# Kernel optimization log

Hardware: AMD Instinct MI355X
Metric: run time of the kernel (lower is better)

## Reference

```python
import jax
import jax.numpy as jnp
from jax import lax

D_MODEL = 1024
BATCH = 4
SEQ = 8192
DEPTH = 2

GRID_W = 64
CTX_LEN = 256
N_GROUPS = 4
GROUP_W = D_MODEL // N_GROUPS
MIX_W = N_GROUPS * GROUP_W

GLA_HEADS = 4
GLA_DK = GROUP_W // (2 * GLA_HEADS)
GLA_DV = GROUP_W // GLA_HEADS
GLA_RANK = 16
GLA_GATE_NORMALIZER = 16.0
GLA_LOG_DECAY_MIN = -1.0
GLA_CHUNK = 64

POOL_WINDOWS = (2, 4, 8, 16)
POOL_CH = GROUP_W // len(POOL_WINDOWS)

SGU_CHUNK = 128
SGU_HEADS = 4
SGU_HD = GROUP_W // SGU_HEADS

CONV_WIDTH = 31
FFN_HIDDEN = 2816
FFN_CONV = 3

GLA_QK = GLA_HEADS * GLA_DK
COLS_A = 2 * GLA_QK + 2 * GROUP_W + 2 * GLA_RANK
COLS_B = GROUP_W
COLS_C = 2 * GROUP_W
COLS_D = 2 * GROUP_W
IN_COLS = COLS_A + COLS_B + COLS_C + COLS_D
MIX_SPLITS = (COLS_A, COLS_A + COLS_B, COLS_A + COLS_B + COLS_C)
GLA_SPLITS = (GLA_QK, 2 * GLA_QK, 2 * GLA_QK + GROUP_W, 2 * GLA_QK + 2 * GROUP_W,
              2 * GLA_QK + 2 * GROUP_W + GLA_RANK)

ALPHA = (2 * DEPTH) ** 0.25
BETA = (8 * DEPTH) ** -0.25
EPS = 1e-6


def _norm(x):
    x32 = x.astype(jnp.float32)
    mu = jnp.mean(x32, axis=-1, keepdims=True)
    var = jnp.mean(jnp.square(x32 - mu), axis=-1, keepdims=True)
    return ((x32 - mu) * lax.rsqrt(var + EPS)).astype(x.dtype)


def layer_norm(x, w, b):
    return _norm(x) * w + b


def modulate(x, shift, scale):
    return _norm(x) * (1 + scale) + shift


def split_heads(t, h):
    b, l, _ = t.shape
    return t.reshape(b, l, h, -1).transpose(0, 2, 1, 3)


def merge_heads(t):
    b, h, l, d = t.shape
    return t.transpose(0, 2, 1, 3).reshape(b, l, h * d)


def _to_chunks(t):
    b, h, l, d = t.shape
    return t.reshape(b, h, l // GLA_CHUNK, GLA_CHUNK, d)


def gla_chunk_summaries(k, v, g):
    cum = jnp.cumsum(g, axis=3)
    cum_last = cum[:, :, :, -1, :]
    k_dec = k * jnp.exp(cum_last[:, :, :, None, :] - cum)
    kv = jnp.einsum('bhncd,bhnce->bhnde', k_dec, v)
    return cum, kv, jnp.exp(cum_last)


def gla_chunk_states(kv, decay, s0):
    def step(s, inp):
        kv_n, dec_n = inp
        return dec_n[..., None] * s + kv_n, s
    s_fin, s_start = lax.scan(step, s0, (jnp.moveaxis(kv, 2, 0), jnp.moveaxis(decay, 2, 0)))
    return jnp.moveaxis(s_start, 0, 2), s_fin


def gla_scan(q, k, v, g, s0):
    b, h, l, dv = v.shape
    q, k, v, g = (_to_chunks(t) for t in (q, k, v, g))
    cum, kv, decay = gla_chunk_summaries(k, v, g)
    s_start, s_fin = gla_chunk_states(kv, decay, s0)
    q_in = q * jnp.exp(cum)
    k_in = k * jnp.exp(-cum)
    tri = jnp.tril(jnp.ones((GLA_CHUNK, GLA_CHUNK), dtype=bool))
    a = jnp.where(tri, jnp.einsum('bhncd,bhnsd->bhncs', q_in, k_in), 0.0)
    o = jnp.einsum('bhncs,bhnse->bhnce', a, v) + jnp.einsum('bhncd,bhnde->bhnce', q_in, s_start)
    return o.reshape(b, h, l, dv), s_fin


def gla_final_state(k, v, g, s0):
    _, kv, decay = gla_chunk_summaries(_to_chunks(k), _to_chunks(v), _to_chunks(g))
    _, s_fin = gla_chunk_states(kv, decay, s0)
    return s_fin


def gla_log_decay(z_low, w_up, b_up):
    logit = z_low @ w_up + b_up
    return jnp.maximum(jax.nn.log_sigmoid(logit) / GLA_GATE_NORMALIZER, GLA_LOG_DECAY_MIN)


def gla_mixer(za_lat, za_ctx, w_gate, b_gate, norm_w, with_ctx_out):
    def prep(za):
        q, k, v, r, low_f, low_b = jnp.split(za.astype(jnp.float32), GLA_SPLITS, axis=-1)
        q = split_heads(q, GLA_HEADS) * GLA_DK ** -0.5
        k = split_heads(k, GLA_HEADS)
        v = split_heads(v, GLA_HEADS)
        g_f = split_heads(gla_log_decay(low_f, w_gate[0], b_gate[0]), GLA_HEADS)
        g_b = split_heads(gla_log_decay(low_b, w_gate[1], b_gate[1]), GLA_HEADS)
        return q, k, v, r, g_f, g_b

    def readout(o, r, dtype):
        o = o * lax.rsqrt(jnp.mean(jnp.square(o), axis=-1, keepdims=True) + EPS)
        return (merge_heads(o) * norm_w * jax.nn.silu(r)).astype(dtype)

    flip = lambda t: jnp.flip(t, axis=2)
    s0 = jnp.zeros((za_ctx.shape[0], GLA_HEADS, GLA_DK, GLA_DV), jnp.float32)
    qc, kc, vc, rc, gfc, gbc = prep(za_ctx)
    if with_ctx_out:
        oc_f, s_f = gla_scan(qc, kc, vc, gfc, s0)
        oc_b, s_b = gla_scan(flip(qc), flip(kc), flip(vc), flip(gbc), s0)
        y_ctx = readout(oc_f + flip(oc_b), rc, za_ctx.dtype)
    else:
        s_f = gla_final_state(kc, vc, gfc, s0)
        s_b = gla_final_state(flip(kc), flip(vc), flip(gbc), s0)
        y_ctx = None
    q, k, v, r, g_f, g_b = prep(za_lat)
    o_f, _ = gla_scan(q, k, v, g_f, s_f)
    o_b, _ = gla_scan(flip(q), flip(k), flip(v), flip(g_b), s_b)
    return readout(o_f + flip(o_b), r, za_lat.dtype), y_ctx


def pool_mixer(zb, pool_w, pool_scale):
    b, l, _ = zb.shape
    x32 = zb.astype(jnp.float32)
    cs = jnp.concatenate([jnp.zeros((b, 1, GROUP_W), jnp.float32), jnp.cumsum(x32, axis=1)], axis=1)
    t = jnp.arange(l)
    outs = []
    for gi, w in enumerate(POOL_WINDOWS):
        lo = jnp.clip(t - w // 2, 0, l)
        hi = jnp.clip(t + w - w // 2, 0, l)
        sl = slice(gi * POOL_CH, (gi + 1) * POOL_CH)
        mean = (cs[:, hi, sl] - cs[:, lo, sl]) / (hi - lo).astype(jnp.float32)[None, :, None]
        outs.append(mean - x32[:, :, sl])
    y = jnp.stack(outs, axis=2).astype(zb.dtype)
    y = jnp.einsum('blgc,gcd->blgd', y, pool_w).reshape(b, l, GROUP_W)
    return y * pool_scale


def sgu_mixer(zc, sgu_w, sgu_b, ln_w, ln_b):
    z = jax.nn.gelu(zc)
    u, v = jnp.split(z, 2, axis=-1)
    v = layer_norm(v, ln_w, ln_b)
    b, l, _ = v.shape
    vh = v.reshape(b, l // SGU_CHUNK, SGU_CHUNK, SGU_HEADS, SGU_HD)
    s = jnp.einsum('hts,bnshd->bnthd', sgu_w, vh) + sgu_b.T[:, :, None]
    return u * s.reshape(b, l, GROUP_W)


def conv_module(zd, conv_w, conv_b, ln_w, ln_b):
    a, g = jnp.split(zd, 2, axis=-1)
    y = a * jax.nn.sigmoid(g)
    y = lax.conv_general_dilated(y, conv_w[:, None, :], window_strides=(1,),
                                 padding=[(CONV_WIDTH // 2, CONV_WIDTH // 2)],
                                 dimension_numbers=('NWC', 'WIO', 'NWC'),
                                 feature_group_count=GROUP_W) + conv_b
    return jax.nn.silu(layer_norm(y, ln_w, ln_b))


def conv_ffn(h, w_up, conv_w, w_down, rows, width):
    b, l, _ = h.shape
    u = (h @ w_up).reshape(b, rows, width, 2 * FFN_HIDDEN)
    u = lax.conv_general_dilated(u, conv_w[:, :, None, :], window_strides=(1, 1), padding='SAME',
                                 dimension_numbers=('NHWC', 'HWIO', 'NHWC'),
                                 feature_group_count=2 * FFN_HIDDEN)
    a, g = jnp.split(u.reshape(b, l, 2 * FFN_HIDDEN), 2, axis=-1)
    return (jax.nn.silu(g) * a) @ w_down


def token_mixer(h_lat, h_ctx, w_in, gla_w_gate, gla_b_gate, gla_norm_w, pool_w, pool_scale,
                sgu_w, sgu_b, sgu_ln_w, sgu_ln_b, cm_conv_w, cm_conv_b, cm_ln_w, cm_ln_b, w_out,
                with_ctx_out):
    def other_groups(z):
        _, zb, zc, zd = jnp.split(z, MIX_SPLITS, axis=-1)
        return [pool_mixer(zb, pool_w, pool_scale),
                sgu_mixer(zc, sgu_w, sgu_b, sgu_ln_w, sgu_ln_b),
                conv_module(zd, cm_conv_w, cm_conv_b, cm_ln_w, cm_ln_b)]
    z_lat = h_lat @ w_in
    z_ctx = h_ctx @ (w_in if with_ctx_out else w_in[:, :COLS_A])
    ya_lat, ya_ctx = gla_mixer(z_lat[..., :COLS_A], z_ctx[..., :COLS_A],
                               gla_w_gate, gla_b_gate, gla_norm_w, with_ctx_out)
    y_lat = jnp.concatenate([ya_lat] + other_groups(z_lat), axis=-1) @ w_out
    y_ctx = (jnp.concatenate([ya_ctx] + other_groups(z_ctx), axis=-1) @ w_out) if with_ctx_out else None
    return y_lat, y_ctx


def setup_inputs(seed: int = 0) -> dict:
    key = jax.random.key(seed)
    ks = jax.random.split(key, 26)

    def nrm(k, shape, scale):
        return jax.random.normal(k, shape, jnp.float32) * scale

    return {
        'x': nrm(ks[0], (BATCH, SEQ, D_MODEL), 1.0),
        'c': nrm(ks[1], (BATCH, D_MODEL), 1.0),
        'ctx': nrm(ks[2], (BATCH, CTX_LEN, D_MODEL), 1.0),
        'c_ctx': nrm(ks[3], (D_MODEL,), 1.0),
        'w_mod': nrm(ks[4], (DEPTH, D_MODEL, 6 * D_MODEL), 0.5 * D_MODEL ** -0.5),
        'b_mod': nrm(ks[5], (DEPTH, 6 * D_MODEL), 0.02),
        'w_in': nrm(ks[6], (DEPTH, D_MODEL, IN_COLS), D_MODEL ** -0.5),
        'gla_w_gate': nrm(ks[7], (DEPTH, 2, GLA_RANK, GLA_QK), GLA_RANK ** -0.5),
        'gla_b_gate': nrm(ks[8], (DEPTH, 2, GLA_QK), 0.02),
        'gla_norm_w': 1.0 + nrm(ks[9], (DEPTH, GROUP_W), 0.02),
        'pool_w': nrm(ks[10], (DEPTH, len(POOL_WINDOWS), POOL_CH, POOL_CH), POOL_CH ** -0.5),
        'pool_scale': 1.0 + nrm(ks[11], (DEPTH, GROUP_W), 0.02),
        'sgu_w': nrm(ks[12], (DEPTH, SGU_HEADS, SGU_CHUNK, SGU_CHUNK), SGU_CHUNK ** -0.5),
        'sgu_b': 1.0 + nrm(ks[13], (DEPTH, SGU_HEADS, SGU_CHUNK), 0.02),
        'sgu_ln_w': 1.0 + nrm(ks[14], (DEPTH, GROUP_W), 0.02),
        'sgu_ln_b': nrm(ks[15], (DEPTH, GROUP_W), 0.02),
        'cm_conv_w': nrm(ks[16], (DEPTH, CONV_WIDTH, GROUP_W), CONV_WIDTH ** -0.5),
        'cm_conv_b': nrm(ks[17], (DEPTH, GROUP_W), 0.02),
        'cm_ln_w': 1.0 + nrm(ks[18], (DEPTH, GROUP_W), 0.02),
        'cm_ln_b': nrm(ks[19], (DEPTH, GROUP_W), 0.02),
        'w_out': nrm(ks[20], (DEPTH, MIX_W, D_MODEL), BETA * MIX_W ** -0.5),
        'ffn_w_up': nrm(ks[21], (DEPTH, D_MODEL, 2 * FFN_HIDDEN), D_MODEL ** -0.5),
        'ffn_conv_w': nrm(ks[22], (DEPTH, FFN_CONV, FFN_CONV, 2 * FFN_HIDDEN), 1.0 / FFN_CONV),
        'ffn_w_down': nrm(ks[23], (DEPTH, FFN_HIDDEN, D_MODEL), BETA * FFN_HIDDEN ** -0.5),
        'post_ln_w': 1.0 + nrm(ks[24], (DEPTH, 2, D_MODEL), 0.02),
        'post_ln_b': nrm(ks[25], (DEPTH, 2, D_MODEL), 0.02),
    }


def reference(x, c, ctx, c_ctx, w_mod, b_mod, w_in, gla_w_gate, gla_b_gate, gla_norm_w,
              pool_w, pool_scale, sgu_w, sgu_b, sgu_ln_w, sgu_ln_b, cm_conv_w, cm_conv_b,
              cm_ln_w, cm_ln_b, w_out, ffn_w_up, ffn_conv_w, ffn_w_down, post_ln_w, post_ln_b):
    rows = x.shape[1] // GRID_W
    ctx_len = ctx.shape[1]
    sc = jax.nn.silu(c)
    sc_ctx = jax.nn.silu(c_ctx)
# ... rest of the reference not shown
```

## Files before the change

### kernel.hip

```cpp
#include <hip/hip_runtime.h>
#include <hip/hip_cooperative_groups.h>
#include <cstdio>
#include <cstdint>
namespace cg = cooperative_groups;

#ifndef PROBE_REP
#define PROBE_REP 0
#define PROBE_PH -1
#define PROBE_PH2 -1
#endif
#ifndef MK_COOP
#define MK_COOP 1
#endif

#define DEVI __device__ __forceinline__
#define LAS __attribute__((address_space(3)))
typedef unsigned short bf16_t;
typedef short bf16x8 __attribute__((ext_vector_type(8)));
typedef float f32x4 __attribute__((ext_vector_type(4)));
typedef float f32x2 __attribute__((ext_vector_type(2)));
typedef unsigned u32x4 __attribute__((ext_vector_type(4)));
typedef unsigned u32x2 __attribute__((ext_vector_type(2)));

constexpr int DM = 1024, SEQ = 8192, CTXL = 256, NLAT = 32768, NCTX = 1024, ROWS = 33792;
constexpr int ZP = 2304;
constexpr int ZQ = 0, ZK = 128, ZV = 256, ZR = 512, ZLF = 768, ZB = 800, ZCU = 1056, ZCV = 1312, ZDA = 1568, ZDG = 1824;
constexpr int FH = 2816, UPITCH = 1280;
constexpr float ALPHA = 1.41421356237f, EPS = 1e-6f;
constexpr int LDS_BYTES = 160 * 1024;
constexpr int NCHUNK64 = 528;

constexpr size_t OFF_CTL = 0;
constexpr size_t OFF_MODS = 4096;
constexpr size_t OFF_SGUW = OFF_MODS + 2ull * 5 * 6144 * 4;
constexpr size_t OFF_POOLW = OFF_SGUW + 2ull * 4 * 128 * 128 * 2;
constexpr size_t OFF_WIN = OFF_POOLW + 2ull * 4 * 64 * 64 * 2;
constexpr size_t OFF_WOUT = OFF_WIN + 2ull * 2304 * 1024 * 2;
constexpr size_t OFF_WUP = OFF_WOUT + 2ull * 1024 * 1024 * 2;
constexpr size_t OFF_WDN = OFF_WUP + 2ull * 5632 * 1024 * 2;
constexpr size_t OFF_X = OFF_WDN + 2ull * 1024 * 2816 * 2;
constexpr size_t OFF_H = OFF_X + (size_t)ROWS * 1024 * 4;
constexpr size_t OFF_R1 = OFF_H + (size_t)ROWS * 1024 * 2;
constexpr size_t OFF_Z = OFF_R1;
constexpr size_t OFF_ST = OFF_Z + (size_t)ROWS * ZP * 2;
constexpr size_t OFF_DEC = OFF_ST + (size_t)NCHUNK64 * 8 * 2048 * 4;
constexpr size_t OFF_U = OFF_R1;
constexpr size_t OFF_ACT = OFF_U + (size_t)ROWS * UPITCH * 2;
constexpr size_t WS_END = OFF_ACT + (size_t)ROWS * FH * 2;
static_assert(WS_END <= 536870912ull, "workspace map exceeds the guaranteed 4 x largest-tensor size");
static_assert(OFF_DEC + (size_t)NCHUNK64 * 8 * 32 * 4 <= WS_END, "mixer scratch must fit");

struct Params {
    const float *x, *c, *ctx, *c_ctx, *w_mod, *b_mod, *w_in, *gla_w_gate, *gla_b_gate, *gla_norm_w, *pool_w, *pool_scale, *sgu_w, *sgu_b,
        *sgu_ln_w, *sgu_ln_b, *cm_conv_w, *cm_conv_b, *cm_ln_w, *cm_ln_b, *w_out, *ffn_w_up, *ffn_conv_w, *ffn_w_down, *post_ln_w, *post_ln_b;
    float* out; unsigned char* ws;
    int wave, pad_;
};

DEVI float bf2f(unsigned v) { return __uint_as_float(v << 16); }
DEVI float bflo(unsigned v) { return __uint_as_float(v << 16); }
DEVI float bfhi(unsigned v) { return __uint_as_float(v & 0xffff0000u); }
DEVI unsigned cvt_pk_bf16(float lo, float hi) { unsigned r; asm volatile("v_cvt_pk_bf16_f32 %0, %1, %2" : "=v"(r) : "v"(lo), "v"(hi)); return r; }
DEVI bf16_t f2bf(float f) { return (bf16_t)(cvt_pk_bf16(f, 0.f) & 0xffffu); }
DEVI int my_lane() { int t; asm volatile("v_mbcnt_lo_u32_b32 %0, -1, 0\n\tv_mbcnt_hi_u32_b32 %0, -1, %0" : "=v"(t)); return t; }
DEVI int my_tid_w(int wave) { return (wave << 6) | my_lane(); }
DEVI float shx(float v, int o, int lane) { return __int_as_float(__builtin_amdgcn_ds_bpermute((lane ^ o) << 2, __float_as_int(v))); }
DEVI float wsum(float v, int lane) {
#pragma unroll
    for (int o = 32; o; o >>= 1) v += shx(v, o, lane);
    return v; }
DEVI float sigmoidf_(float x) { return __builtin_amdgcn_rcpf(1.0f + __expf(-x)); }
DEVI float siluf_(float x) { return x * __builtin_amdgcn_rcpf(1.0f + __expf(-x)); }
DEVI float geluf_(float x) { const float u = 0.7978845608f * (x + 0.044715f * x * x * x); return x * __builtin_amdgcn_rcpf(1.0f + __expf(-2.0f * u)); }
DEVI float logsigf_(float x) { return fminf(x, 0.f) - log1pf(__expf(-fabsf(x))); }
#define MFMA16(a, b, c) __builtin_amdgcn_mfma_f32_16x16x32_bf16((a), (b), (c), 0, 0, 0)

namespace pg8 {
constexpr int BM = 256, BK = 64, HALF = 128, HTB = HALF * BK * 2, STAGE_BYTES = 8 * HTB, NXCD = 8, WGM = 8;
DEVI int lds_byte(int r, int c) { const int st = (r >> 4) * 2 + (c >> 5), rr = r & 15, cc = c & 31, ob = rr * 64 + cc * 2; return st * 1024 + (ob ^ (((ob >> 9) & 1) << 5)); }
DEVI void stage_rc(int b, int& R, int& C) { const int st = b / 1024, sb = b % 1024, swz = sb ^ (((sb >> 9) & 1) << 5); R = (st >> 1) * 16 + swz / 64; C = (st & 1) * 32 + (swz % 64) / 2; }
DEVI int perm32(int rho) { const int n = rho >> 4, i = rho & 15; return 8 * (i >> 2) + 4 * n + (i & 3); }
struct Unit { int pm, pn; };
struct Gemm { const bf16_t* A; const bf16_t* Bt; int M, N, K; };
struct StaticOrder {
    int nM, nN, nwg, G, c;
    DEVI void init(int M, int N, int G_, int c_) { nM = M / BM; nN = N / BM; nwg = nM * nN; G = G_; c = c_; }
    DEVI bool next(int i, Unit& u) const {
        const long L = (long)i * G + c; if (L >= nwg) return false;
        int wgid = (int)L; { const int q = nwg / NXCD, r = nwg % NXCD, xcd = wgid % NXCD, off = wgid / NXCD; wgid = (xcd < r ? xcd * (q + 1) : r * (q + 1) + (xcd - r) * q) + off; }
        const int nig = WGM * nN, gid = wgid / nig, fm = gid * WGM, gsz = (nM - fm) < WGM ? (nM - fm) : WGM;
        u.pm = fm + ((wgid % nig) % gsz); u.pn = (wgid % nig) / gsz; return true;
    }
    DEVI void a_ready(const Unit&) const {}
    DEVI void done(const Unit&) const {}
};

struct EpiBf16 {
    static constexpr bool PERM = true;
    bf16_t* O; int ldc;
    DEVI void operator()(const f32x4 (&acc)[2][2][4][2], const Unit& u, int wr, int wc, int, int) const {
        const int ln = my_lane(), fr = ln & 15, fq = ln >> 4;
        const int row0 = u.pm * BM + wr * 64 + fr; const int col0 = u.pn * BM + wc * 32 + 8 * fq;
#pragma unroll
        for (int ai = 0; ai < 2; ++ai)
#pragma unroll
            for (int m = 0; m < 4; ++m) { bf16_t* rowp = O + (size_t)(row0 + ai * HALF + m * 16) * ldc + col0;
#pragma unroll
                for (int bj = 0; bj < 2; ++bj) { const f32x4 v0 = acc[ai][bj][m][0], v1 = acc[ai][bj][m][1];
                    u32x4 w; w.x = cvt_pk_bf16(v0[0], v0[1]); w.y = cvt_pk_bf16(v0[2], v0[3]); w.z = cvt_pk_bf16(v1[0], v1[1]); w.w = cvt_pk_bf16(v1[2], v1[3]);
                    *(u32x4*)(rowp + bj * HALF) = w; } }
    }
};
struct EpiRes {
    static constexpr bool PERM = true;
    float* X; const float* srcL; const float* srcC; const float* mods; int goff; int mode;
    DEVI void operator()(const f32x4 (&acc)[2][2][4][2], const Unit& u, int wr, int wc, int, int) const {
        const int ln = my_lane(), fr = ln & 15, fq = ln >> 4;
        const int rowt = u.pm * BM; const int b = rowt < NLAT ? (rowt >> 13) : 4;
        float* dst = X + (size_t)rowt * DM;
        const float* src = (mode == 0) ? (rowt < NLAT ? srcL + (size_t)rowt * DM : srcC + (size_t)(rowt - NLAT) * DM) : dst;
        const float al = (mode == 0) ? ALPHA : 1.0f;
        const int rl = wr * 64 + fr;
        const int col0 = u.pn * BM + wc * 32 + 8 * fq;
        const float* gp = mods + b * 6144 + goff + col0;
        f32x4 gv[2][2];
#pragma unroll
        for (int bj = 0; bj < 2; ++bj)
#pragma unroll
            for (int n = 0; n < 2; ++n) gv[bj][n] = *(const f32x4*)(gp + bj * HALF + n * 4);
#pragma unroll
        for (int ai = 0; ai < 2; ++ai)
#pragma unroll
            for (int m = 0; m < 4; ++m) { const size_t ro = (size_t)(rl + ai * HALF + m * 16) * DM + col0;
#pragma unroll
                for (int bj = 0; bj < 2; ++bj) { const f32x4 x0 = *(const f32x4*)(src + ro + bj * HALF), x1 = *(const f32x4*)(src + ro + bj * HALF + 4);
                    *(f32x4*)(dst + ro + bj * HALF) = al * x0 + gv[bj][0] * acc[ai][bj][m][0];
                    *(f32x4*)(dst + ro + bj * HALF + 4) = al * x1 + gv[bj][1] * acc[ai][bj][m][1]; } }
    }
};

template <class Epi, class Sched>
DEVI void gemm_phase(LAS unsigned char* lds, const Gemm g, const Sched& S, const Epi& E, int wave) {
    const int tid = my_tid_w(wave), wid = __builtin_amdgcn_readfirstlane(tid >> 6), lane = tid & 63, wr = wid >> 2, wc = wid & 3, fr = lane & 15, fq = lane >> 4;
    const int K = g.K, nt = K / BK;
    unsigned voffA[2], voffB[2];
#pragma unroll
    for (int i = 0; i < 2; ++i) { int R, C; stage_rc(tid * 16 + i * 8192, R, C); const int Rb = Epi::PERM ? ((R & ~31) + perm32(R & 31)) : R;
        voffA[i] = (unsigned)(R * K + C) * 2u; voffB[i] = (unsigned)(Rb * K + C) * 2u; }
    const size_t kstep = (size_t)(BK * 2);
    const size_t hstep = (size_t)HALF * K * 2;
    const size_t tstep = 2 * hstep;
    const unsigned ldsw = (unsigned)wid * 1024u;
    const int aoff = lds_byte(wr * 64 + fr, fq * 8), boff = lds_byte(wc * 32 + fr, fq * 8);
#define PG8_SA(b, h) (((b) * 2 + (h)) * HTB)
#define PG8_SB(b, h) ((4 + (b) * 2 + (h)) * HTB)
#define PG8_STAGE(bufoff, gbase, voff) do { _Pragma("unroll") for (int _i = 0; _i < 2; ++_i) \
        __builtin_amdgcn_global_load_lds((const unsigned*)((const char*)(gbase) + (voff)[_i]), (LAS unsigned*)(lds + (bufoff) + ldsw + _i * 8192), 16, 0, 0); } while (0)
#define PG8_LDA(dst, b, h) do { _Pragma("unroll") for (int m = 0; m < 4; ++m) _Pragma("unroll") for (int k = 0; k < 2; ++k) dst[m][k] = *(const LAS bf16x8*)(lds + PG8_SA(b, h) + aoff + m * 2048 + k * 1024); } while (0)
#define PG8_LDB(dst, b, h) do { _Pragma("unroll") for (int n = 0; n < 2; ++n) _Pragma("unroll") for (int k = 0; k < 2; ++k) dst[n][k] = *(const LAS bf16x8*)(lds + PG8_SB(b, h) + boff + n * 2048 + k * 1024); } while (0)
#define PG8_MMA(ai, bj, At, Bt) do { __builtin_amdgcn_s_setprio(1); _Pragma("unroll") for (int m = 0; m < 4; ++m) _Pragma("unroll") for (int n = 0; n < 2; ++n) _Pragma("unroll") for (int k = 0; k < 2; ++k) \
        acc[ai][bj][m][n] = __builtin_amdgcn_mfma_f32_16x16x32_bf16(Bt[n][k], At[m][k], acc[ai][bj][m][n], 0, 0, 0); __builtin_amdgcn_s_setprio(0); } while (0)
#define PG8_WAIT_V(n) asm volatile("s_waitcnt vmcnt(" #n ")" ::: "memory")
#define PG8_WAIT_L(n) asm volatile("s_waitcnt lgkmcnt(" #n ")" ::: "memory")
#define PG8_BAR __builtin_amdgcn_s_barrier()
#define PG8_SCHED __builtin_amdgcn_sched_barrier(0)
    Unit cur, nxt; int ui = 0;
    if (!S.next(0, cur)) return;
    f32x4 acc[2][2][4][2];
#pragma unroll
    for (int a = 0; a < 2; ++a)
#pragma unroll
        for (int b = 0; b < 2; ++b)
#pragma unroll
            for (int m = 0; m < 4; ++m)
#pragma unroll
                for (int n = 0; n < 2; ++n) acc[a][b][m][n] = (f32x4){0.f, 0.f, 0.f, 0.f};
    bf16x8 At[4][2], B0[2][2], B1[2][2];
    const char* cA = (const char*)g.A + (size_t)cur.pm * tstep; const char* cB = (const char*)g.Bt + (size_t)cur.pn * tstep;
    S.a_ready(cur);
    PG8_STAGE(PG8_SB(0, 0), cB, voffB); PG8_STAGE(PG8_SA(0, 0), cA, voffA); PG8_STAGE(PG8_SB(0, 1), cB + hstep, voffB); PG8_STAGE(PG8_SA(0, 1), cA + hstep, voffA);
    if (wr == 1) PG8_BAR;
    PG8_WAIT_V(4); PG8_BAR;
    PG8_STAGE(PG8_SB(1, 0), cB + kstep, voffB); PG8_STAGE(PG8_SA(1, 0), cA + kstep, voffA); PG8_STAGE(PG8_SB(1, 1), cB + hstep + kstep, voffB);
    PG8_WAIT_V(6); PG8_BAR;
    for (;;) {
        const bool has_next = S.next(ui + 1, nxt);
// ... 348 lines not shown
        for (int i = 0; i < 16; ++i) { const int t = dir ? (seg * 16 + 15 - i) : (seg * 16 + i); run += G[t * 128 + col]; loc[i] = run; }
        WG[seg * 128 + col] = run;
        __syncthreads();
        float off = 0.f;
#pragma unroll
        for (int sg = 0; sg < 4; ++sg) { const float v = WG[sg * 128 + col]; off += (dir ? (sg > seg) : (sg < seg)) ? v : 0.f; }
#pragma unroll
        for (int i = 0; i < 16; ++i) { const int t = dir ? (seg * 16 + 15 - i) : (seg * 16 + i); G[t * 128 + col] = loc[i] + off; }
    }
    __syncthreads();
}

DEVI void gla_sum_item(unsigned char* lds, const Params& p, int l, const Tile tl) {
    const int tid = my_tid_w(p.wave), wid = tid >> 6, lane = tid & 63, fr = lane & 15, fq = lane >> 4;
    const bf16_t* z = (const bf16_t*)(p.ws + OFF_Z);
    float* ST = (float*)(p.ws + OFF_ST); float* DEC = (float*)(p.ws + OFF_DEC);
    const float* G = (const float*)(lds + GL_G); bf16_t* KD = (bf16_t*)(lds + GL_KD); const bf16_t* vT = (const bf16_t*)(lds + GL_VT);
    const int cid = tl.row0 >> 6;
    gla_load_common(p.wave, lds, z, tl, p.gla_w_gate + (size_t)l * 4096, p.gla_b_gate + l * 256);
    for (int dir = 0; dir < 2; ++dir) {
        gla_gates(lds, p, l, dir);
        { const int col = tid & 127, tq = tid >> 7; const float cl = G[(dir ? 0 : 63) * 128 + col];
            bf16_t kr[16];
#pragma unroll
            for (int tt = 0; tt < 16; ++tt) kr[tt] = z[(size_t)(tl.row0 + tq * 16 + tt) * ZP + ZK + col];
            float kd[16];
#pragma unroll
            for (int tt = 0; tt < 16; ++tt) kd[tt] = bf2f(kr[tt]) * __expf(cl - G[(tq * 16 + tt) * 128 + col]);
            u32x4 w0, w1;
            w0.x = cvt_pk_bf16(kd[0], kd[1]); w0.y = cvt_pk_bf16(kd[2], kd[3]); w0.z = cvt_pk_bf16(kd[4], kd[5]); w0.w = cvt_pk_bf16(kd[6], kd[7]);
            w1.x = cvt_pk_bf16(kd[8], kd[9]); w1.y = cvt_pk_bf16(kd[10], kd[11]); w1.z = cvt_pk_bf16(kd[12], kd[13]); w1.w = cvt_pk_bf16(kd[14], kd[15]);
            *(u32x4*)(KD + col * 72 + tq * 16) = w0; *(u32x4*)(KD + col * 72 + tq * 16 + 8) = w1;
            if (tid < 128) DEC[((size_t)(cid * 4 + (col >> 5)) * 2 + dir) * 32 + (col & 31)] = __expf(cl); }
        __syncthreads();
        { const int h = wid >> 1, mt = wid & 1;
            const bf16x8 a0 = *(const bf16x8*)(KD + (h * 32 + mt * 16 + fr) * 72 + fq * 8), a1 = *(const bf16x8*)(KD + (h * 32 + mt * 16 + fr) * 72 + 32 + fq * 8);
#pragma unroll
            for (int nt = 0; nt < 4; ++nt) { const bf16x8 b0 = *(const bf16x8*)(vT + (h * 64 + nt * 16 + fr) * 72 + fq * 8), b1 = *(const bf16x8*)(vT + (h * 64 + nt * 16 + fr) * 72 + 32 + fq * 8);
                f32x4 acc = (f32x4){0.f, 0.f, 0.f, 0.f}; acc = MFMA16(b0, a0, acc); acc = MFMA16(b1, a1, acc);
                *(f32x4*)(ST + ((size_t)(cid * 4 + h) * 2 + dir) * 2048 + (mt * 16 + fr) * 64 + nt * 16 + 4 * fq) = acc; } }
        __syncthreads();
    }
}

DEVI void gla_scan_phase(const Params& p) {
    float* ST = (float*)(p.ws + OFF_ST); const float* DEC = (const float*)(p.ws + OFF_DEC);
    for (int gt = blockIdx.x * 512 + my_tid_w(p.wave); gt < 65536; gt += gridDim.x * 512) {
        const int chain = gt >> 11, e = gt & 2047; const int dir = chain & 1, h = (chain >> 1) & 3, b = chain >> 3; const int d = e >> 6;
        float S = 0.f;
        for (int s0 = 0; s0 < 132; s0 += 12) {
            float kv[12], dc[12];
#pragma unroll
            for (int j = 0; j < 12; ++j) { const int s = s0 + j; const int cid = (s < 4) ? (512 + b * 4 + (dir ? 3 - s : s)) : (b * 128 + (dir ? 131 - s : s - 4));
                const size_t slot = (size_t)(cid * 4 + h) * 2 + dir; kv[j] = ST[slot * 2048 + e]; dc[j] = DEC[slot * 32 + d]; }
#pragma unroll
            for (int j = 0; j < 12; ++j) { const int s = s0 + j; const int cid = (s < 4) ? (512 + b * 4 + (dir ? 3 - s : s)) : (b * 128 + (dir ? 131 - s : s - 4));
                const size_t slot = (size_t)(cid * 4 + h) * 2 + dir; ST[slot * 2048 + e] = S; S = dc[j] * S + kv[j]; }
        }
    }
}

DEVI void gla_out_item(unsigned char* lds, const Params& p, int l, const Tile tl) {
    const int tid = my_tid_w(p.wave), wid = tid >> 6, lane = tid & 63, fr = lane & 15, fq = lane >> 4;
    const bf16_t* z = (const bf16_t*)(p.ws + OFF_Z);
    bf16_t* ycat = (bf16_t*)(p.ws + OFF_H);
    const float* ST = (const float*)(p.ws + OFF_ST);
    const float* G = (const float*)(lds + GL_G); bf16_t* QIN = (bf16_t*)(lds + GL_QIN); bf16_t* KIN = (bf16_t*)(lds + GL_KIN); bf16_t* STT = (bf16_t*)(lds + GL_STT);
    const bf16_t* vT = (const bf16_t*)(lds + GL_VT); bf16_t* AB = (bf16_t*)(lds + GL_G) + wid * 2304;
    const int cid = tl.row0 >> 6; const int h = wid >> 1, half = wid & 1;
    gla_load_common(p.wave, lds, z, tl, p.gla_w_gate + (size_t)l * 4096, p.gla_b_gate + l * 256);
    f32x4 o[2][4];
#pragma unroll
    for (int mi = 0; mi < 2; ++mi)
#pragma unroll
        for (int nt = 0; nt < 4; ++nt) o[mi][nt] = (f32x4){0.f, 0.f, 0.f, 0.f};
    for (int dir = 0; dir < 2; ++dir) {
        gla_gates(lds, p, l, dir);
        { const int col = tid & 127, tq = tid >> 7;
#pragma unroll 1
            for (int hb = 0; hb < 2; ++hb) {
                bf16_t qr[8], kr[8]; const bf16_t* zp = z + (size_t)(tl.row0 + tq * 16 + hb * 8) * ZP + col;
#pragma unroll
                for (int tt = 0; tt < 8; ++tt) { qr[tt] = zp[(size_t)tt * ZP + ZQ]; kr[tt] = zp[(size_t)tt * ZP + ZK]; }
#pragma unroll
                for (int tt = 0; tt < 8; ++tt) { const int t = tq * 16 + hb * 8 + tt; const float cum = G[t * 128 + col];
                    const float q = bf2f(qr[tt]) * 0.17677669529663687f * __expf(cum);
                    const float k = bf2f(kr[tt]) * __expf(-cum);
                    QIN[t * 136 + col] = f2bf(q); KIN[t * 136 + col] = f2bf(k); } }
            { const int he = tid & 255, dq = tid >> 8; const float* sp = ST + ((size_t)(cid * 4 + (he >> 6)) * 2 + dir) * 2048 + (dq * 16) * 64 + (he & 63);
                float sv[16];
#pragma unroll
                for (int j = 0; j < 16; ++j) sv[j] = sp[j * 64];
                u32x4 w0, w1;
                w0.x = cvt_pk_bf16(sv[0], sv[1]); w0.y = cvt_pk_bf16(sv[2], sv[3]); w0.z = cvt_pk_bf16(sv[4], sv[5]); w0.w = cvt_pk_bf16(sv[6], sv[7]);
                w1.x = cvt_pk_bf16(sv[8], sv[9]); w1.y = cvt_pk_bf16(sv[10], sv[11]); w1.z = cvt_pk_bf16(sv[12], sv[13]); w1.w = cvt_pk_bf16(sv[14], sv[15]);
                *(u32x4*)(STT + he * 40 + dq * 16) = w0; *(u32x4*)(STT + he * 40 + dq * 16 + 8) = w1; } }
        __syncthreads();
#pragma unroll
        for (int mi = 0; mi < 2; ++mi) { const int t = (half * 2 + mi) * 16 + fr; const bf16x8 qa = *(const bf16x8*)(QIN + t * 136 + h * 32 + fq * 8);
#pragma unroll
            for (int st = 0; st < 4; ++st) { const bf16x8 kb = *(const bf16x8*)(KIN + (st * 16 + fr) * 136 + h * 32 + fq * 8);
                f32x4 acc = (f32x4){0.f, 0.f, 0.f, 0.f}; acc = MFMA16(kb, qa, acc);
                const int s0 = st * 16 + 4 * fq;
#pragma unroll
                for (int j = 0; j < 4; ++j) { const int s = s0 + j; const bool keep = dir ? (s >= t) : (s <= t); acc[j] = keep ? acc[j] : 0.f; }
                u32x2 w; w.x = cvt_pk_bf16(acc[0], acc[1]); w.y = cvt_pk_bf16(acc[2], acc[3]);
                *(u32x2*)(AB + (mi * 16 + fr) * 72 + s0) = w; } }
        __syncthreads();
#pragma unroll
        for (int mi = 0; mi < 2; ++mi) { const int t = (half * 2 + mi) * 16 + fr;
            const bf16x8 aa0 = *(const bf16x8*)(AB + (mi * 16 + fr) * 72 + fq * 8), aa1 = *(const bf16x8*)(AB + (mi * 16 + fr) * 72 + 32 + fq * 8);
            const bf16x8 qa = *(const bf16x8*)(QIN + t * 136 + h * 32 + fq * 8);
#pragma unroll
            for (int nt = 0; nt < 4; ++nt) { const int er = h * 64 + nt * 16 + fr;
                const bf16x8 vb0 = *(const bf16x8*)(vT + er * 72 + fq * 8), vb1 = *(const bf16x8*)(vT + er * 72 + 32 + fq * 8), sb = *(const bf16x8*)(STT + er * 40 + fq * 8);
                o[mi][nt] = MFMA16(vb0, aa0, o[mi][nt]); o[mi][nt] = MFMA16(vb1, aa1, o[mi][nt]); o[mi][nt] = MFMA16(sb, qa, o[mi][nt]); } }
        __syncthreads();
    }
#pragma unroll
    for (int mi = 0; mi < 2; ++mi) { const int t = (half * 2 + mi) * 16 + fr; float ss = 0.f;
#pragma unroll
        for (int nt = 0; nt < 4; ++nt) ss += o[mi][nt][0] * o[mi][nt][0] + o[mi][nt][1] * o[mi][nt][1] + o[mi][nt][2] * o[mi][nt][2] + o[mi][nt][3] * o[mi][nt][3];
        ss += shx(ss, 16, lane); ss += shx(ss, 32, lane);
        const float rs = rsqrtf(ss * (1.0f / 64.0f) + EPS);
#pragma unroll
        for (int nt = 0; nt < 4; ++nt) { const int col = h * 64 + nt * 16 + 4 * fq; const f32x4 nw = *(const f32x4*)(p.gla_norm_w + l * 256 + col);
            const u32x2 raw = *(const u32x2*)(z + (size_t)(tl.row0 + t) * ZP + ZR + col);
            const float v0 = o[mi][nt][0] * rs * nw[0] * siluf_(bflo(raw.x)), v1 = o[mi][nt][1] * rs * nw[1] * siluf_(bfhi(raw.x)), v2 = o[mi][nt][2] * rs * nw[2] * siluf_(bflo(raw.y)), v3 = o[mi][nt][3] * rs * nw[3] * siluf_(bfhi(raw.y));
            u32x2 w; w.x = cvt_pk_bf16(v0, v1); w.y = cvt_pk_bf16(v2, v3);
            *(u32x2*)(ycat + (size_t)(tl.row0 + t) * DM + col) = w; } }
    __syncthreads();
}

DEVI void mix_phase(unsigned char* lds, const Params& p, int l) {
    const int n64 = (l == 0) ? 528 : 512, n128 = (l == 0) ? 264 : 256;
    const int nD = n64, nS = 528, nB = n64, nC = n128;
    const int total = nD + nS + nB + nC;
    for (int item = blockIdx.x; item < total; item += gridDim.x) {
        int it = item;
        if (it < nD) { cm_item(lds, p, l, tile_of(it, 64)); continue; }
        it -= nD;
        if (it < nS) { gla_sum_item(lds, p, l, tile_of(it, 64)); continue; }
        it -= nS;
        if (it < nB) { pool_item(lds, p, l, tile_of(it, 64)); continue; }
        it -= nB;
        sgu_item(lds, p, l, tile_of(it, 128));
    }
}
DEVI void gla_out_phase(unsigned char* lds, const Params& p, int l) {
    const int n64 = (l == 0) ? 528 : 512;
    for (int item = blockIdx.x; item < n64; item += gridDim.x) gla_out_item(lds, p, l, tile_of(item, 64));
}

DEVI void ffnconv_phase(unsigned char* lds, const Params& p, int l, int chunk) {
    const int lane = my_lane(); const int tg = p.wave;
    const int nu = c_cnu[chunk], u0 = c_cu0[chunk]; const int kc = FH;
    const int ntile = (l == 0) ? 528 : 512, npx = ntile >> 3;
    const bf16_t* U = (const bf16_t*)(p.ws + OFF_U); bf16_t* ACT = (bf16_t*)(p.ws + OFF_ACT);
    const int xg = blockIdx.x & 7, slot = blockIdx.x >> 3, nslot = gridDim.x >> 3;
    float wA[9][2], wG[9][2];
#pragma unroll
    for (int t = 0; t < 9; ++t) { wA[t][0] = 0.f; wA[t][1] = 0.f; wG[t][0] = 0.f; wG[t][1] = 0.f; }
    int cur_uu = -1;
    for (int j = slot; j < nu * npx; j += nslot) {
        const int uu = j / npx, rt = xg * npx + (j % npx); const Tile tl = tile_of(rt, 64);
        if (uu != cur_uu) {
#pragma unroll
            for (int t = 0; t < 9; ++t) { const float* wp = p.ffn_conv_w + ((size_t)l * 9 + t) * 5632 + (u0 + uu) * 128 + lane * 2;
                const f32x2 a = *(const f32x2*)wp, g = *(const f32x2*)(wp + FH); wA[t][0] = a[0]; wA[t][1] = a[1]; wG[t][0] = g[0]; wG[t][1] = g[1]; }
            cur_uu = uu;
        }
        const bool lat = tl.L == SEQ; const int gr = tl.T0 >> 6;
        const int c0 = tg * 8; const int seqc0 = (lat ? 0 : tl.T0) + c0, width = lat ? 64 : CTXL;
        float aA[8][2], aG[8][2];
#pragma unroll
        for (int t = 0; t < 8; ++t) { aA[t][0] = 0.f; aA[t][1] = 0.f; aG[t][0] = 0.f; aG[t][1] = 0.f; }
#pragma unroll
        for (int dr = 0; dr < 3; ++dr) {
            const bool rvalid = lat ? (gr + dr - 1 >= 0 && gr + dr - 1 < 128) : (dr == 1);
            if (rvalid) {
                const bf16_t* pb = U + ((size_t)(tl.row0 + (lat ? (dr - 1) * 64 : 0) + c0 - 1) * UPITCH + uu * 256 + lane * 2);
                unsigned va[10], vg[10];
#pragma unroll
                for (int q = 0; q < 10; ++q) { const int col = seqc0 + q - 1; va[q] = 0u; vg[q] = 0u;
                    if (col >= 0 && col < width) { va[q] = *(const unsigned*)(pb + (size_t)q * UPITCH); vg[q] = *(const unsigned*)(pb + (size_t)q * UPITCH + 128); } }
#pragma unroll
                for (int t = 0; t < 8; ++t)
#pragma unroll
                    for (int dc = 0; dc < 3; ++dc) { const int tap = dr * 3 + dc; const unsigned a = va[t + dc], g = vg[t + dc];
                        aA[t][0] += bflo(a) * wA[tap][0]; aA[t][1] += bfhi(a) * wA[tap][1]; aG[t][0] += bflo(g) * wG[tap][0]; aG[t][1] += bfhi(g) * wG[tap][1]; }
            }
        }
        bf16_t* ap = ACT + (size_t)(tl.row0 + c0) * kc + (u0 + uu) * 128 + lane * 2;
#pragma unroll
        for (int t = 0; t < 8; ++t) *(unsigned*)(ap + (size_t)t * kc) = cvt_pk_bf16(siluf_(aG[t][0]) * aA[t][0], siluf_(aG[t][1]) * aA[t][1]);
    }
}

DEVI void grid_barrier(unsigned* ctr, unsigned target) {
    asm volatile("s_waitcnt vmcnt(0)" ::: "memory");
    __syncthreads();
    if (threadIdx.x == 0) {
        __builtin_amdgcn_fence(__ATOMIC_RELEASE, "agent");
        asm volatile("s_waitcnt vmcnt(0)" ::: "memory");
        __hip_atomic_fetch_add(ctr, 1u, __ATOMIC_RELAXED, __HIP_MEMORY_SCOPE_AGENT);
        unsigned spins = 0;
        while (__hip_atomic_load(ctr, __ATOMIC_RELAXED, __HIP_MEMORY_SCOPE_AGENT) < target) { __builtin_amdgcn_s_sleep(1); if (++spins > (1u << 24)) break; }
        __builtin_amdgcn_fence(__ATOMIC_ACQUIRE, "agent");
        asm volatile("s_waitcnt vmcnt(0)" ::: "memory");
    }
    __syncthreads();
}

constexpr int PH_PER_LAYER = 19, N_PHASES = 1 + 2 * PH_PER_LAYER;

DEVI void run_phase(unsigned char* shm, const Params& p, int ph) {
    LAS unsigned char* lds3 = (LAS unsigned char*)shm;
    unsigned char* ws = p.ws;
    const float* mods = (const float*)(ws + OFF_MODS);
    float* X = (float*)(ws + OFF_X); bf16_t* H = (bf16_t*)(ws + OFF_H); bf16_t* Z = (bf16_t*)(ws + OFF_Z); bf16_t* U = (bf16_t*)(ws + OFF_U); bf16_t* ACT = (bf16_t*)(ws + OFF_ACT);
    if (ph == 0) { prep_phase(shm, p); return; }
    const int l = (ph - 1) / PH_PER_LAYER, k = (ph - 1) % PH_PER_LAYER;
    const float* ml = mods + l * 5 * 6144;
    const int Mrows = (l == 0) ? ROWS : NLAT;
    pg8::StaticOrder S;
    switch (k) {
    case 0: if (l == 0) ln_phase(p.wave, p.x, p.ctx, ROWS, nullptr, nullptr, nullptr, nullptr, ml, 0, H); break;
    case 1: { pg8::Gemm g{H, (const bf16_t*)(ws + OFF_WIN) + (size_t)l * 2304 * 1024, ROWS, ZP, 1024}; S.init(g.M, g.N, gridDim.x, blockIdx.x);
        pg8::EpiBf16 E{Z, ZP}; pg8::gemm_phase(lds3, g, S, E, p.wave); } break;
    case 2: mix_phase(shm, p, l); break;
    case 3: gla_scan_phase(p); break;
    case 4: gla_out_phase(shm, p, l); break;
    case 5: { pg8::Gemm g{H, (const bf16_t*)(ws + OFF_WOUT) + (size_t)l * 1024 * 1024, Mrows, 1024, 1024}; S.init(g.M, g.N, gridDim.x, blockIdx.x);
        pg8::EpiRes E{X, l == 0 ? p.x : X, l == 0 ? p.ctx : X + (size_t)NLAT * DM, ml, 2 * 1024, 0}; pg8::gemm_phase(lds3, g, S, E, p.wave); } break;
    case 6: ln_phase(p.wave, X, X + (size_t)NLAT * DM, Mrows, p.post_ln_w + (l * 2 + 0) * 1024, p.post_ln_b + (l * 2 + 0) * 1024, X, nullptr, ml, 3 * 1024, H); break;
    case 7: case 9: case 11: case 13: case 15: { const int ch = (k - 7) >> 1; const int u0 = c_cu0[ch], nu = c_cnu[ch];
        pg8::Gemm g{H, (const bf16_t*)(ws + OFF_WUP) + (size_t)l * 5632 * 1024 + (size_t)u0 * 256 * 1024, Mrows, nu * 256, 1024}; S.init(g.M, g.N, gridDim.x, blockIdx.x);
        pg8::EpiBf16 E{U, UPITCH}; pg8::gemm_phase(lds3, g, S, E, p.wave); } break;
    case 8: case 10: case 12: case 14: case 16: ffnconv_phase(shm, p, l, (k - 8) >> 1); break;
    case 17: { pg8::Gemm g{ACT, (const bf16_t*)(ws + OFF_WDN) + (size_t)l * 1024 * FH, Mrows, 1024, FH}; S.init(g.M, g.N, gridDim.x, blockIdx.x);
        pg8::EpiRes E{X, X, X + (size_t)NLAT * DM, ml, 5 * 1024, 0}; pg8::gemm_phase(lds3, g, S, E, p.wave); } break;
    case 18:
        if (l == 0) ln_phase(p.wave, X, X + (size_t)NLAT * DM, ROWS, p.post_ln_w + (l * 2 + 1) * 1024, p.post_ln_b + (l * 2 + 1) * 1024, X, nullptr, mods + 5 * 6144, 0, H);
        else ln_phase(p.wave, X, X + (size_t)NLAT * DM, NLAT, p.post_ln_w + (l * 2 + 1) * 1024, p.post_ln_b + (l * 2 + 1) * 1024, nullptr, p.out, nullptr, 0, nullptr);
        break;
    }
}

__global__ void __launch_bounds__(512, 2) mega(Params p, int ph_lo, int ph_hi, int coop) {
    extern __shared__ __attribute__((aligned(16))) unsigned char shm[];
    unsigned* ctr = (unsigned*)(p.ws + OFF_CTL);
    unsigned epoch = 0;
    Params q = p; q.wave = __builtin_amdgcn_readfirstlane((int)(threadIdx.x >> 6));
    for (int ph = ph_lo; ph < ph_hi; ++ph) {
        if (ph == 1 + PH_PER_LAYER) continue;
        run_phase(shm, q, ph);
#if PROBE_REP > 0
        if (ph == PROBE_PH || ph == PROBE_PH2) for (int rep = 0; rep < PROBE_REP; ++rep) { ++epoch; grid_barrier(ctr, epoch * gridDim.x); run_phase(shm, q, ph); }
#endif
        if (coop && ph + 1 < ph_hi) {
            if (ph == 0) cg::this_grid().sync();
            else { ++epoch; grid_barrier(ctr, epoch * gridDim.x); }
        }
    }
}

extern "C" void kernel_launch(void* const* d_in, const int* in_sizes, int n_in, void* d_out, int out_size, void* d_ws, size_t ws_size, hipStream_t stream) {
    static int grid = 0;
    if (grid == 0) {
        if (n_in != 26 || ws_size < WS_END) { fprintf(stderr, "kernel_launch: unexpected n_in %d / ws_size %zu (need %zu)\n", n_in, ws_size, (size_t)WS_END); grid = -1; return; }
        int dev = 0, cus = 0, per_cu = 0;
        hipGetDevice(&dev); hipDeviceGetAttribute(&cus, hipDeviceAttributeMultiprocessorCount, dev);
        if (hipFuncSetAttribute((const void*)mega, hipFuncAttributeMaxDynamicSharedMemorySize, LDS_BYTES) != hipSuccess) { fprintf(stderr, "kernel_launch: hipFuncSetAttribute failed\n"); grid = -1; return; }
        if (hipOccupancyMaxActiveBlocksPerMultiprocessor(&per_cu, (const void*)mega, 512, LDS_BYTES) != hipSuccess || per_cu < 1) { fprintf(stderr, "kernel_launch: occupancy query says %d\n", per_cu); per_cu = 1; }
        (void)hipGetLastError();
        grid = cus * 1;
    }
    if (grid < 0) return;
    Params p{};
    const float** pp = (const float**)&p;
    for (int i = 0; i < 26; ++i) pp[i] = (const float*)d_in[i];
    p.wave = 0; p.pad_ = 0;
    p.out = (float*)d_out; p.ws = (unsigned char*)d_ws;
#if MK_COOP
    hipMemsetAsync((char*)d_ws + OFF_CTL, 0, 4096, stream);
    int lo = 0, hi = N_PHASES, coop = 1;
    void* args[] = {&p, &lo, &hi, &coop};
    hipError_t e = hipLaunchCooperativeKernel((const void*)mega, dim3(grid), dim3(512), args, LDS_BYTES, stream);
    if (e != hipSuccess) fprintf(stderr, "cooperative launch failed: %s (grid %d)\n", hipGetErrorString(e), grid);
#else
    for (int ph = 0; ph < N_PHASES; ++ph) {
        if (ph == 1 + PH_PER_LAYER) continue;
        hipLaunchKernelGGL(mega, dim3(grid), dim3(512), LDS_BYTES, stream, p, ph, ph + 1, 0);
    }
#endif
}
```

Before: 3.854 ms.

## Use hierarchical per-XCD grid barrier and prefetch next conv item loads

Replaces the single global-counter grid barrier with a two-level barrier: blocks first gather on a per-XCD counter, then one leader per XCD arrives at a top-level counter and releases its XCD via a generation flag. The aim is to cut contention on one atomic and the cross-die traffic at each of the roughly 37 phase barriers. Separately, the FFN depthwise conv phase now issues global loads for the next work item before computing the current one, with masking applied after the load instead of branching. In exchange it uses more registers for the double buffer, does unconditional (clamped) loads, and adds barrier complexity with timeout handling.

```diff
diff --git a/kernel.hip b/kernel.hip
--- a/kernel.hip
+++ b/kernel.hip
@@ -31,7 +31,7 @@
 constexpr int NCHUNK64 = 528;
 
 constexpr size_t OFF_CTL = 0;
-constexpr size_t OFF_MODS = 4096;
+constexpr size_t OFF_MODS = 16384;
 constexpr size_t OFF_SGUW = OFF_MODS + 2ull * 5 * 6144 * 4;
 constexpr size_t OFF_POOLW = OFF_SGUW + 2ull * 4 * 128 * 128 * 2;
 constexpr size_t OFF_WIN = OFF_POOLW + 2ull * 4 * 64 * 64 * 2;
@@ -686,62 +686,127 @@
     for (int item = blockIdx.x; item < n64; item += gridDim.x) gla_out_item(lds, p, l, tile_of(item, 64));
 }
 
+struct ConvItem { int uu, row0, c0, seqc0, width, gr; bool lat; };
+DEVI ConvItem conv_decode(int j, int npx, int xg, int tg) {
+    ConvItem it; it.uu = j / npx; const Tile tl = tile_of(xg * npx + (j % npx), 64);
+    it.lat = tl.L == SEQ; it.gr = tl.T0 >> 6; it.row0 = tl.row0; it.c0 = tg * 8; it.seqc0 = (it.lat ? 0 : tl.T0) + it.c0; it.width = it.lat ? 64 : CTXL; return it;
+}
+DEVI void conv_issue(const ConvItem& it, const bf16_t* U, int lane, unsigned (&va)[3][10], unsigned (&vg)[3][10]) {
+#pragma unroll
+    for (int dr = 0; dr < 3; ++dr) {
+        const bool rvalid = it.lat ? (it.gr + dr - 1 >= 0 && it.gr + dr - 1 < 128) : (dr == 1);
+        const int rbase = rvalid ? (it.row0 + (it.lat ? (dr - 1) * 64 : 0)) : it.row0;
+        const bf16_t* pb = U + ((size_t)(rbase + it.c0) * UPITCH + it.uu * 256 + lane * 2);
+#pragma unroll
+        for (int q = 0; q < 10; ++q) { const int col = it.seqc0 + q - 1; const bool cvalid = col >= 0 && col < it.width;
+            const bf16_t* pq = pb + (cvalid ? (q - 1) : 0) * UPITCH;
+            va[dr][q] = *(const unsigned*)pq; vg[dr][q] = *(const unsigned*)(pq + 128); }
+    }
+}
 DEVI void ffnconv_phase(unsigned char* lds, const Params& p, int l, int chunk) {
     const int lane = my_lane(); const int tg = p.wave;
     const int nu = c_cnu[chunk], u0 = c_cu0[chunk]; const int kc = FH;
     const int ntile = (l == 0) ? 528 : 512, npx = ntile >> 3;
     const bf16_t* U = (const bf16_t*)(p.ws + OFF_U); bf16_t* ACT = (bf16_t*)(p.ws + OFF_ACT);
-    const int xg = blockIdx.x & 7, slot = blockIdx.x >> 3, nslot = gridDim.x >> 3;
+    const int xg = blockIdx.x & 7, slot = blockIdx.x >> 3, nslot = gridDim.x >> 3, jend = nu * npx;
     float wA[9][2], wG[9][2];
 #pragma unroll
     for (int t = 0; t < 9; ++t) { wA[t][0] = 0.f; wA[t][1] = 0.f; wG[t][0] = 0.f; wG[t][1] = 0.f; }
     int cur_uu = -1;
-    for (int j = slot; j < nu * npx; j += nslot) {
-        const int uu = j / npx, rt = xg * npx + (j % npx); const Tile tl = tile_of(rt, 64);
-        if (uu != cur_uu) {
-#pragma unroll
-            for (int t = 0; t < 9; ++t) { const float* wp = p.ffn_conv_w + ((size_t)l * 9 + t) * 5632 + (u0 + uu) * 128 + lane * 2;
+    unsigned va[3][10], vg[3][10], na[3][10], ng[3][10];
+    int j = slot;
+    if (j < jend) { const ConvItem it = conv_decode(j, npx, xg, tg); conv_issue(it, U, lane, va, vg); }
+    for (; j < jend; j += nslot) {
+        const ConvItem it = conv_decode(j, npx, xg, tg);
+        const int jn = j + nslot;
+        if (jn < jend) { const ConvItem nx = conv_decode(jn, npx, xg, tg); conv_issue(nx, U, lane, na, ng); }
+        if (it.uu != cur_uu) {
+#pragma unroll
+            for (int t = 0; t < 9; ++t) { const float* wp = p.ffn_conv_w + ((size_t)l * 9 + t) * 5632 + (u0 + it.uu) * 128 + lane * 2;
                 const f32x2 a = *(const f32x2*)wp, g = *(const f32x2*)(wp + FH); wA[t][0] = a[0]; wA[t][1] = a[1]; wG[t][0] = g[0]; wG[t][1] = g[1]; }
-            cur_uu = uu;
+            cur_uu = it.uu;
         }
-        const bool lat = tl.L == SEQ; const int gr = tl.T0 >> 6;
-        const int c0 = tg * 8; const int seqc0 = (lat ? 0 : tl.T0) + c0, width = lat ? 64 : CTXL;
         float aA[8][2], aG[8][2];
 #pragma unroll
         for (int t = 0; t < 8; ++t) { aA[t][0] = 0.f; aA[t][1] = 0.f; aG[t][0] = 0.f; aG[t][1] = 0.f; }
 #pragma unroll
         for (int dr = 0; dr < 3; ++dr) {
-            const bool rvalid = lat ? (gr + dr - 1 >= 0 && gr + dr - 1 < 128) : (dr == 1);
-            if (rvalid) {
-                const bf16_t* pb = U + ((size_t)(tl.row0 + (lat ? (dr - 1) * 64 : 0) + c0 - 1) * UPITCH + uu * 256 + lane * 2);
-                unsigned va[10], vg[10];
-#pragma unroll
-                for (int q = 0; q < 10; ++q) { const int col = seqc0 + q - 1; va[q] = 0u; vg[q] = 0u;
-                    if (col >= 0 && col < width) { va[q] = *(const unsigned*)(pb + (size_t)q * UPITCH); vg[q] = *(const unsigned*)(pb + (size_t)q * UPITCH + 128); } }
-#pragma unroll
-                for (int t = 0; t < 8; ++t)
-#pragma unroll
-                    for (int dc = 0; dc < 3; ++dc) { const int tap = dr * 3 + dc; const unsigned a = va[t + dc], g = vg[t + dc];
-                        aA[t][0] += bflo(a) * wA[tap][0]; aA[t][1] += bfhi(a) * wA[tap][1]; aG[t][0] += bflo(g) * wG[tap][0]; aG[t][1] += bfhi(g) * wG[tap][1]; }
-            }
+            const bool rvalid = it.lat ? (it.gr + dr - 1 >= 0 && it.gr + dr - 1 < 128) : (dr == 1);
+#pragma unroll
+            for (int q = 0; q < 10; ++q) { const int col = it.seqc0 + q - 1; const bool ok = rvalid && col >= 0 && col < it.width;
+                va[dr][q] = ok ? va[dr][q] : 0u; vg[dr][q] = ok ? vg[dr][q] : 0u; }
+#pragma unroll
+            for (int t = 0; t < 8; ++t)
+#pragma unroll
+                for (int dc = 0; dc < 3; ++dc) { const int tap = dr * 3 + dc; const unsigned a = va[dr][t + dc], g = vg[dr][t + dc];
+                    aA[t][0] += bflo(a) * wA[tap][0]; aA[t][1] += bfhi(a) * wA[tap][1]; aG[t][0] += bflo(g) * wG[tap][0]; aG[t][1] += bfhi(g) * wG[tap][1]; }
         }
-        bf16_t* ap = ACT + (size_t)(tl.row0 + c0) * kc + (u0 + uu) * 128 + lane * 2;
+        bf16_t* ap = ACT + (size_t)(it.row0 + it.c0) * kc + (u0 + it.uu) * 128 + lane * 2;
 #pragma unroll
         for (int t = 0; t < 8; ++t) *(unsigned*)(ap + (size_t)t * kc) = cvt_pk_bf16(siluf_(aG[t][0]) * aA[t][0], siluf_(aG[t][1]) * aA[t][1]);
-    }
-}
-
-DEVI void grid_barrier(unsigned* ctr, unsigned target) {
+#pragma unroll
+        for (int dr = 0; dr < 3; ++dr)
+#pragma unroll
+            for (int q = 0; q < 10; ++q) { va[dr][q] = na[dr][q]; vg[dr][q] = ng[dr][q]; }
+    }
+}
+
+#define XB_TMO      128
+#define XB_XCNT(j)  (256  + 64 * (j))
+#define XB_XSUB(j)  (1280 + 64 * (j))
+#define XB_XGEN(j)  (2304 + 64 * (j))
+#define XB_TOP      3328
+#define XB_TOPGEN   3392
+#define XB_SPIN_CAP (1u << 22)
+DEVI unsigned xb_ld(unsigned* p) { return __hip_atomic_load(p, __ATOMIC_RELAXED, __HIP_MEMORY_SCOPE_AGENT); }
+DEVI unsigned xb_add(unsigned* p, unsigned v) { return __hip_atomic_fetch_add(p, v, __ATOMIC_RELAXED, __HIP_MEMORY_SCOPE_AGENT); }
+DEVI unsigned xb_xcc_id() { return (unsigned)__builtin_amdgcn_s_getreg((3 << 11) | 20) & 0xFu; }
+#define XB_SPIN(cond, bar) do { unsigned _sp = 0; while (cond) { __builtin_amdgcn_s_sleep(1); \
+    if ((++_sp & 255u) == 0u) { if (xb_ld(&(bar)[XB_TMO])) break; if (_sp > XB_SPIN_CAP) { atomicAdd(&(bar)[XB_TMO], 1u); break; } } } } while (0)
+struct XcdBarrier { unsigned* bar; unsigned x; volatile LAS unsigned* st; };
+DEVI XcdBarrier xcd_barrier_post(unsigned* bar, volatile LAS unsigned* st) {
+    XcdBarrier b; b.bar = bar; b.x = xb_xcc_id(); b.st = st;
+    if (threadIdx.x == 0) (void)xb_add(&bar[XB_XCNT(b.x)], 1u);
+    return b;
+}
+DEVI void xcd_barrier_complete(unsigned* bar, unsigned x, unsigned& nloc, unsigned& nx) {
+    const unsigned G = gridDim.x * gridDim.y * gridDim.z;
+    unsigned sum, cnt, mine, sp = 0u;
+    for (;;) {
+        sum = 0u; cnt = 0u; mine = 0u;
+#pragma unroll
+        for (unsigned j = 0; j < 16; ++j) { const unsigned c = xb_ld(&bar[XB_XCNT(j)]); sum += c; cnt += (c > 0u) ? 1u : 0u; mine = (j == x) ? c : mine; }
+        if (sum == G) break;
+        __builtin_amdgcn_s_sleep(1);
+        if ((++sp & 255u) == 0u) { if (xb_ld(&bar[XB_TMO])) break; if (sp > XB_SPIN_CAP) { atomicAdd(&bar[XB_TMO], 1u); break; } }
+    }
+    nloc = mine > 0u ? mine : 1u; nx = cnt > 0u ? cnt : 1u;
+}
+DEVI void xcd_barrier(const XcdBarrier& b) {
     asm volatile("s_waitcnt vmcnt(0)" ::: "memory");
     __syncthreads();
     if (threadIdx.x == 0) {
-        __builtin_amdgcn_fence(__ATOMIC_RELEASE, "agent");
-        asm volatile("s_waitcnt vmcnt(0)" ::: "memory");
-        __hip_atomic_fetch_add(ctr, 1u, __ATOMIC_RELAXED, __HIP_MEMORY_SCOPE_AGENT);
-        unsigned spins = 0;
-        while (__hip_atomic_load(ctr, __ATOMIC_RELAXED, __HIP_MEMORY_SCOPE_AGENT) < target) { __builtin_amdgcn_s_sleep(1); if (++spins > (1u << 24)) break; }
-        __builtin_amdgcn_fence(__ATOMIC_ACQUIRE, "agent");
-        asm volatile("s_waitcnt vmcnt(0)" ::: "memory");
+        unsigned* bar = b.bar;
+        __builtin_amdgcn_s_waitcnt(0);
+        unsigned nloc = b.st[0], nx = b.st[1];
+        if (nloc == 0u) { xcd_barrier_complete(bar, b.x, nloc, nx); b.st[0] = nloc; b.st[1] = nx; }
+        const unsigned old = xb_add(&bar[XB_XSUB(b.x)], 1u);
+        const unsigned gen = old / nloc;
+        if (old + 1u == (gen + 1u) * nloc) {
+            __builtin_amdgcn_fence(__ATOMIC_RELEASE, "agent");
+            asm volatile("s_waitcnt vmcnt(0)" ::: "memory");
+            const unsigned og = xb_add(&bar[XB_TOP], 1u);
+            const unsigned tg = og / nx;
+            if (og + 1u == (tg + 1u) * nx) xb_add(&bar[XB_TOPGEN], 1u);
+            else XB_SPIN(xb_ld(&bar[XB_TOPGEN]) == tg, bar);
+            __builtin_amdgcn_fence(__ATOMIC_ACQUIRE, "agent");
+            xb_add(&bar[XB_XGEN(b.x)], 1u);
+            asm volatile("s_waitcnt vmcnt(0)" ::: "memory");
+        } else {
+            XB_SPIN(xb_ld(&bar[XB_XGEN(b.x)]) == gen, bar);
+            __builtin_amdgcn_fence(__ATOMIC_ACQUIRE, "agent");
+            asm volatile("s_waitcnt vmcnt(0)" ::: "memory");
+        }
     }
     __syncthreads();
 }
@@ -783,18 +848,21 @@
 
 __global__ void __launch_bounds__(512, 2) mega(Params p, int ph_lo, int ph_hi, int coop) {
     extern __shared__ __attribute__((aligned(16))) unsigned char shm[];
-    unsigned* ctr = (unsigned*)(p.ws + OFF_CTL);
-    unsigned epoch = 0;
+    unsigned* bar = (unsigned*)(p.ws + OFF_CTL);
+    volatile LAS unsigned* st = (volatile LAS unsigned*)((LAS unsigned char*)shm + (LDS_BYTES - 16));
+    if (threadIdx.x == 0) { st[0] = 0u; st[1] = 0u; }
+    __syncthreads();
+    const XcdBarrier xb = xcd_barrier_post(bar, st);
     Params q = p; q.wave = __builtin_amdgcn_readfirstlane((int)(threadIdx.x >> 6));
     for (int ph = ph_lo; ph < ph_hi; ++ph) {
         if (ph == 1 + PH_PER_LAYER) continue;
         run_phase(shm, q, ph);
 #if PROBE_REP > 0
-        if (ph == PROBE_PH || ph == PROBE_PH2) for (int rep = 0; rep < PROBE_REP; ++rep) { ++epoch; grid_barrier(ctr, epoch * gridDim.x); run_phase(shm, q, ph); }
+        if (ph == PROBE_PH || ph == PROBE_PH2) for (int rep = 0; rep < PROBE_REP; ++rep) { xcd_barrier(xb); run_phase(shm, q, ph); }
 #endif
         if (coop && ph + 1 < ph_hi) {
             if (ph == 0) cg::this_grid().sync();
-            else { ++epoch; grid_barrier(ctr, epoch * gridDim.x); }
+            else xcd_barrier(xb);
         }
     }
 }
@@ -817,7 +885,7 @@
     p.wave = 0; p.pad_ = 0;
     p.out = (float*)d_out; p.ws = (unsigned char*)d_ws;
 #if MK_COOP
-    hipMemsetAsync((char*)d_ws + OFF_CTL, 0, 4096, stream);
+    hipMemsetAsync((char*)d_ws + OFF_CTL, 0, 16384, stream);
     int lo = 0, hi = N_PHASES, coop = 1;
     void* args[] = {&p, &lo, &hi, &coop};
     hipError_t e = hipLaunchCooperativeKernel((const void*)mega, dim3(grid), dim3(512), args, LDS_BYTES, stream);
```

New measurement: 3.362 ms. 1.15x faster.
